# Kernel optimization log

Measured on AMD Instinct MI355X. Metric: run time of the kernel, lower is better.

Reference implementation:

```python
"""Hybrid bidirectional encoder trunk: DEPTH pre-norm residual layers over a 2-D token grid.

Even layers: one combined input projection whose columns feed two parallel head groups,
  A = grouped-query attention (per-head RMS-normalised q/k, 2-D axial rotary positions), and
  B = multi-head latent attention (low-rank q and kv latents, decoupled shared rotary key with
      the same 2-D axial rotary scheme). Their head outputs are concatenated and pass through
  one output projection.
Odd layers: C = 2-D neighbourhood attention (clamped min(8,ROWS) x 16 window, keys/values
  gathered per query, learned per-head 2-D relative position bias).
Every layer is followed by a squared-ReLU MLP. Final RMSNorm.

Inputs: x (BATCH, SEQ, D_MODEL) float32 plus per-layer parameter stacks.
Output: (BATCH, SEQ, D_MODEL).
"""
import jax, jax.numpy as jnp
from jax import lax

D_MODEL = 1024
BATCH = 4
SEQ = 8192
DEPTH = 2

GRID_W = 64
HEAD_DIM = 64
Q_BLOCK = 128
ROPE_THETA = 10000.0
EPS = 1e-6
A_HEADS = 8
A_KV_HEADS = 2
B_HEADS = 8
B_Q_RANK = 384
B_KV_RANK = 256
B_NOPE = 64
B_ROPE = 32
B_V = 64
C_HEADS = 16
C_WIN_ROWS = 8
C_WIN_COLS = 16
D_FF = 4 * D_MODEL

A_Q = A_HEADS * HEAD_DIM
A_KV = A_KV_HEADS * HEAD_DIM
EVEN_SPLITS = (A_Q, A_Q + A_KV, A_Q + 2 * A_KV, A_Q + 2 * A_KV + B_Q_RANK,
               A_Q + 2 * A_KV + B_Q_RANK + B_KV_RANK)
EVEN_IN = A_Q + 2 * A_KV + B_Q_RANK + B_KV_RANK + B_ROPE
MIX_WIDTH = A_HEADS * HEAD_DIM + B_HEADS * B_V
C_WIDTH = C_HEADS * HEAD_DIM
N_EVEN = (DEPTH + 1) // 2
N_ODD = DEPTH // 2


def rmsnorm(x, g):
    xf = x.astype(jnp.float32)
    y = xf * lax.rsqrt(jnp.mean(xf * xf, axis=-1, keepdims=True) + EPS)
    return (y * g.astype(jnp.float32)).astype(x.dtype)


def rope_1d(x, pos):
    d = x.shape[-1]
    inv = ROPE_THETA ** (-jnp.arange(0, d, 2, dtype=jnp.float32) / d)
    ang = pos[:, None] * inv[None, :]
    cos = jnp.cos(ang)[:, None, :].astype(x.dtype)
    sin = jnp.sin(ang)[:, None, :].astype(x.dtype)
    x1, x2 = jnp.split(x, 2, axis=-1)
    return jnp.concatenate([x1 * cos - x2 * sin, x2 * cos + x1 * sin], axis=-1)


def axial_rope(x, row, col):
    xr, xc = jnp.split(x, 2, axis=-1)
    return jnp.concatenate([rope_1d(xr, row), rope_1d(xc, col)], axis=-1)


def block_attention(q, k, v, scale):
    """Bidirectional softmax attention swept over 128-query blocks.
    q: (B,S,Hq,D) k: (B,S,Hkv,D) v: (B,S,Hkv,Dv) -> (B,S,Hq,Dv)."""
    b, s, hq, d = q.shape
    hkv = k.shape[2]
    g = hq // hkv
    nblk = s // Q_BLOCK
    qb = q.reshape(b, nblk, Q_BLOCK, hkv, g, d).transpose(1, 0, 3, 4, 2, 5)
    kt = k.transpose(0, 2, 1, 3)
    vt = v.transpose(0, 2, 1, 3)

    def one(qblk):
        sc = jnp.einsum('bkgqd,bksd->bkgqs', qblk, kt).astype(jnp.float32) * scale
        p = jax.nn.softmax(sc, axis=-1).astype(vt.dtype)
        return jnp.einsum('bkgqs,bksd->bkgqd', p, vt)

    o = lax.map(one, qb)
    return o.transpose(1, 0, 4, 2, 3, 5).reshape(b, s, hq, -1)


def hybrid_attention(h, w_in, a_q_norm, a_k_norm, b_q_norm, b_w_uq, b_kv_norm, b_w_ukv,
                     w_out, row, col):
    b, s, _ = h.shape
    z = h @ w_in
    qa, ka, va, cq, ckv, kr = jnp.split(z, EVEN_SPLITS, axis=-1)
    qa = axial_rope(rmsnorm(qa.reshape(b, s, A_HEADS, HEAD_DIM), a_q_norm), row, col)
    ka = axial_rope(rmsnorm(ka.reshape(b, s, A_KV_HEADS, HEAD_DIM), a_k_norm), row, col)
    va = va.reshape(b, s, A_KV_HEADS, HEAD_DIM)
    oa = block_attention(qa, ka, va, HEAD_DIM ** -0.5)
    qb = (rmsnorm(cq, b_q_norm) @ b_w_uq).reshape(b, s, B_HEADS, B_NOPE + B_ROPE)
    q_nope, q_rope = jnp.split(qb, (B_NOPE,), axis=-1)
    q_rope = axial_rope(q_rope, row, col)
    kvb = (rmsnorm(ckv, b_kv_norm) @ b_w_ukv).reshape(b, s, B_HEADS, B_NOPE + B_V)
    k_nope, vb = jnp.split(kvb, (B_NOPE,), axis=-1)
    k_rope = axial_rope(kr[:, :, None, :], row, col)
    q_full = jnp.concatenate([q_nope, q_rope], axis=-1)
    k_full = jnp.concatenate([k_nope, jnp.broadcast_to(k_rope, (b, s, B_HEADS, B_ROPE))], axis=-1)
    ob = block_attention(q_full, k_full, vb, (B_NOPE + B_ROPE) ** -0.5)
    mixed = jnp.concatenate([oa.reshape(b, s, -1), ob.reshape(b, s, -1)], axis=-1)
    return mixed @ w_out


def neighbourhood_attention(h, w_qkv, rpb, w_out):
    b, s, _ = h.shape
    rows = s // GRID_W
    wr = min(C_WIN_ROWS, rows)
    wc = C_WIN_COLS
    nblk = s // Q_BLOCK
    q, k, v = jnp.split(h @ w_qkv, 3, axis=-1)
    q = q.reshape(b, s, C_HEADS, HEAD_DIM).transpose(0, 2, 1, 3)
    k = k.reshape(b, s, C_HEADS, HEAD_DIM).transpose(0, 2, 1, 3)
    v = v.reshape(b, s, C_HEADS, HEAD_DIM).transpose(0, 2, 1, 3)
    t = jnp.arange(s, dtype=jnp.int32)
    qr, qc = t // GRID_W, t % GRID_W
    rs = jnp.clip(qr - wr // 2, 0, rows - wr)
    cs = jnp.clip(qc - wc // 2, 0, GRID_W - wc)
    kr = rs[:, None, None] + jnp.arange(wr, dtype=jnp.int32)[None, :, None]
    kc = cs[:, None, None] + jnp.arange(wc, dtype=jnp.int32)[None, None, :]
    idx = (kr * GRID_W + kc).reshape(s, wr * wc)
    ridx = jnp.broadcast_to(kr - qr[:, None, None] + (C_WIN_ROWS - 1), (s, wr, wc)).reshape(s, -1)
    cidx = jnp.broadcast_to(kc - qc[:, None, None] + (C_WIN_COLS - 1), (s, wr, wc)).reshape(s, -1)
    qbk = q.reshape(b, C_HEADS, nblk, Q_BLOCK, HEAD_DIM).transpose(2, 0, 1, 3, 4)
    blk = lambda a: a.reshape(nblk, Q_BLOCK, -1)
    scale = HEAD_DIM ** -0.5

    def one(args):
        qblk, iblk, rblk, cblk = args
        kg = jnp.take(k, iblk, axis=2)
        vg = jnp.take(v, iblk, axis=2)
        bias = rpb[:, rblk, cblk].astype(jnp.float32)
        sc = jnp.einsum('bhqd,bhqkd->bhqk', qblk, kg).astype(jnp.float32) * scale + bias[None]
        p = jax.nn.softmax(sc, axis=-1).astype(vg.dtype)
        return jnp.einsum('bhqk,bhqkd->bhqd', p, vg)

    o = lax.map(one, (qbk, blk(idx), blk(ridx), blk(cidx)))
    o = o.transpose(1, 0, 3, 2, 4).reshape(b, s, C_WIDTH)
    return o @ w_out


def sq_relu_mlp(h, w_up, w_down):
    u = jax.nn.relu(h @ w_up)
    return (u * u) @ w_down


def setup_inputs(seed: int = 0) -> dict:
    key = jax.random.key(seed)
    ks = jax.random.split(key, 20)

    def w(k, shape, fan_in):
        return jax.random.normal(k, shape, jnp.float32) * (fan_in ** -0.5)

    def gain(k, shape):
        return 1.0 + 0.05 * jax.random.normal(k, shape, jnp.float32)

    return {
        "x": jax.random.normal(ks[0], (BATCH, SEQ, D_MODEL), jnp.float32),
        "norm_mix": gain(ks[1], (DEPTH, D_MODEL)),
        "ev_w_in": w(ks[2], (N_EVEN, D_MODEL, EVEN_IN), D_MODEL),
        "ev_a_q_norm": gain(ks[3], (N_EVEN, HEAD_DIM)),
        "ev_a_k_norm": gain(ks[4], (N_EVEN, HEAD_DIM)),
        "ev_b_q_norm": gain(ks[5], (N_EVEN, B_Q_RANK)),
        "ev_b_w_uq": w(ks[6], (N_EVEN, B_Q_RANK, B_HEADS * (B_NOPE + B_ROPE)), B_Q_RANK),
        "ev_b_kv_norm": gain(ks[7], (N_EVEN, B_KV_RANK)),
        "ev_b_w_ukv": w(ks[8], (N_EVEN, B_KV_RANK, B_HEADS * (B_NOPE + B_V)), B_KV_RANK),
        "ev_w_out": w(ks[9], (N_EVEN, MIX_WIDTH, D_MODEL), MIX_WIDTH),
        "od_w_qkv": w(ks[10], (N_ODD, D_MODEL, 3 * C_WIDTH), D_MODEL),
        "od_rpb": 0.1 * jax.random.normal(ks[11], (N_ODD, C_HEADS, 2 * C_WIN_ROWS - 1, 2 * C_WIN_COLS - 1), jnp.float32),
        "od_w_out": w(ks[12], (N_ODD, C_WIDTH, D_MODEL), C_WIDTH),
        "norm_ffn": gain(ks[13], (DEPTH, D_MODEL)),
        "ffn_w_up": w(ks[14], (DEPTH, D_MODEL, D_FF), D_MODEL),
        "ffn_w_down": w(ks[15], (DEPTH, D_FF, D_MODEL), D_FF),
        "final_norm": gain(ks[16], (D_MODEL,)),
    }


def reference(x, norm_mix, ev_w_in, ev_a_q_norm, ev_a_k_norm, ev_b_q_norm, ev_b_w_uq,
              ev_b_kv_norm, ev_b_w_ukv, ev_w_out, od_w_qkv, od_rpb, od_w_out,
              norm_ffn, ffn_w_up, ffn_w_down, final_norm):
    s = x.shape[1]
    t = jnp.arange(s, dtype=jnp.int32)
    row = (t // GRID_W).astype(jnp.float32)
    col = (t % GRID_W).astype(jnp.float32)
    h = x
    for layer in range(DEPTH):
        i = layer // 2
        hn = rmsnorm(h, norm_mix[layer])
        if layer % 2 == 0:
            h = h + hybrid_attention(hn, ev_w_in[i], ev_a_q_norm[i], ev_a_k_norm[i],
                                     ev_b_q_norm[i], ev_b_w_uq[i], ev_b_kv_norm[i],
                                     ev_b_w_ukv[i], ev_w_out[i], row, col)
        else:
            h = h + neighbourhood_attention(hn, od_w_qkv[i], od_rpb[i], od_w_out[i])
        h = h + sq_relu_mlp(rmsnorm(h, norm_ffn[layer]), ffn_w_up[layer], ffn_w_down[layer])
    return rmsnorm(h, final_norm)
```

## Files before the change

### kernel.hip

```cpp
#include <hip/hip_runtime.h>
#include <hip/hip_cooperative_groups.h>
#include <cstdio>
#include <cstdint>
#include <cmath>
namespace cg = cooperative_groups;
namespace pg8 {
#define PG8_LAS __attribute__((address_space(3)))
typedef unsigned short bf16_t;
typedef short bf16x8 __attribute__((ext_vector_type(8)));
typedef float f32x4 __attribute__((ext_vector_type(4)));
typedef unsigned u32x4 __attribute__((ext_vector_type(4)));
constexpr int BM = 256, BK = 64, HALF = 128, HTB = HALF * BK * 2  , STAGE_BYTES = 8 * HTB, NXCD = 8, WGM = 8;

__host__ __device__ __forceinline__ int lds_byte(int r, int c) { const int st = (r >> 4) * 2 + (c >> 5), rr = r & 15, cc = c & 31, ob = rr * 64 + cc * 2; return st * 1024 + (ob ^ (((ob >> 9) & 1) << 5)); }
__host__ __device__ __forceinline__ void stage_rc(int b, int& R, int& C) { const int st = b / 1024, sb = b % 1024, swz = sb ^ (((sb >> 9) & 1) << 5); R = (st >> 1) * 16 + swz / 64; C = (st & 1) * 32 + (swz % 64) / 2; }
__host__ __device__ __forceinline__ int perm32(int rho) { const int n = rho >> 4, i = rho & 15; return 8 * (i >> 2) + 4 * n + (i & 3); }

struct Unit { int pm, pn; };
struct Gemm { const bf16_t* A; const bf16_t* Bt; int M, N, K; };

struct StaticOrder {
    int nM, nN, nwg, G, c, rep = 1;
    __host__ __device__ void init(int M, int N, int G_, int c_) { nM = M / BM; nN = N / BM; nwg = nM * nN; G = G_; c = c_; }
    __host__ __device__ bool next(int i, Unit& u) const {
// ... 121 lines not shown
            PG8_LDB(B0, 1, 0); PG8_LDB(B1, 1, 1); PG8_SCHED; PG8_LDA(At, 1, 0); PG8_STAGE(PG8_SA(0, 1), a2 + hstep, voffA);
            PG8_WAIT_V(8); PG8_WAIT_L(0); PG8_BAR; PG8_MMA(0, 0, At, B0); PG8_MMA(0, 1, At, B1); PG8_BAR; PG8_SCHED;
            PG8_LDA(At, 1, 1); PG8_STAGE(PG8_SB(1, 0), b3, voffB); PG8_STAGE(PG8_SB(1, 1), b3 + hstep, voffB); PG8_STAGE(PG8_SA(1, 0), a3, voffA);
            PG8_WAIT_V(8); PG8_WAIT_L(0); PG8_BAR; PG8_MMA(1, 0, At, B0); PG8_MMA(1, 1, At, B1); PG8_BAR; PG8_SCHED;
            } else {
            PG8_LDB(B0, 0, 0); PG8_SCHED; PG8_LDA(At, 0, 0); PG8_STAGE(PG8_SA(1, 1), a1 + hstep, voffA);
            PG8_WAIT_L(8); PG8_BAR; PG8_WAIT_L(0); PG8_MMA(0, 0, At, B0); PG8_BAR; PG8_SCHED;
            PG8_LDB(B1, 0, 1); PG8_STAGE(PG8_SB(0, 0), b2, voffB);
            PG8_BAR; PG8_WAIT_L(0); PG8_MMA(0, 1, At, B1); PG8_BAR;
            PG8_LDA(At, 0, 1); PG8_STAGE(PG8_SA(0, 0), a2, voffA);
            PG8_BAR; PG8_WAIT_L(0); PG8_MMA(1, 0, At, B0); PG8_BAR; PG8_SCHED;
            PG8_STAGE(PG8_SB(0, 1), b2 + hstep, voffB);
            PG8_WAIT_V(6); PG8_BAR; PG8_MMA(1, 1, At, B1); PG8_BAR;
            PG8_LDB(B0, 1, 0); PG8_SCHED; PG8_LDA(At, 1, 0); PG8_STAGE(PG8_SA(0, 1), a2 + hstep, voffA);
            PG8_WAIT_L(8); PG8_BAR; PG8_WAIT_L(0); PG8_MMA(0, 0, At, B0); PG8_BAR; PG8_SCHED;
            PG8_LDB(B1, 1, 1); PG8_STAGE(PG8_SB(1, 0), b3, voffB);
            PG8_BAR; PG8_WAIT_L(0); PG8_MMA(0, 1, At, B1); PG8_BAR;
            PG8_LDA(At, 1, 1); PG8_STAGE(PG8_SA(1, 0), a3, voffA);
            PG8_BAR; PG8_WAIT_L(0); PG8_MMA(1, 0, At, B0); PG8_BAR; PG8_SCHED;
            PG8_STAGE(PG8_SB(1, 1), b3 + hstep, voffB);
            PG8_WAIT_V(6); PG8_BAR; PG8_MMA(1, 1, At, B1); PG8_BAR;
            }
        }
        if constexpr (ALIGN_EPI) { if (wr == 0) PG8_BAR; }
        if constexpr (!Epi::AFTER_DRAIN) { E(acc, cur, wr, wc, fr, fq); S.done(cur); }
        if (!has_next) break;
#pragma unroll
        for (int a = 0; a < 2; ++a)
#pragma unroll
            for (int b = 0; b < 2; ++b)
#pragma unroll
                for (int m = 0; m < 4; ++m)
#pragma unroll
                    for (int n = 0; n < 2; ++n) acc[a][b][m][n] = (f32x4){0.f, 0.f, 0.f, 0.f};
        cur = nxt; cA = nA; cB = nB; ++ui;
        if constexpr (ALIGN_EPI) { if (wr == 1) PG8_BAR; }
    }
    PG8_WAIT_V(0);
    if constexpr (!ALIGN_EPI) { if (wr == 0) PG8_BAR; }
    PG8_BAR;
    if constexpr (Epi::AFTER_DRAIN) { E.fused(acc, cur, wr, wc, fr, fq, lds, wid, lane); S.done(cur); }
#undef PG8_SA
#undef PG8_SB
#undef PG8_STAGE
#undef PG8_LDA
#undef PG8_LDB
#undef PG8_MMA
#undef PG8_WAIT_V
#undef PG8_WAIT_L
#undef PG8_BAR
#undef PG8_SCHED
}
}
namespace att {
using bf16x8 = __attribute__((ext_vector_type(8))) short;
using s16x4 = __attribute__((ext_vector_type(4))) short;
using f32x16 = __attribute__((ext_vector_type(16))) float;
using u32x4 = __attribute__((ext_vector_type(4))) unsigned;
typedef unsigned short bf16_t;
#define ALAS __attribute__((address_space(3)))
constexpr int KSLOT = 12288, VSLOT = 8192;
constexpr int NSLOT = 4;
constexpr int L_K = 0, L_V = NSLOT * KSLOT, L_WS = L_V + NSLOT * VSLOT, L_OST = L_WS + 8 * 64 * 4, L_RPB = L_OST + 8 * 4096, L_END = L_RPB + 2048;
constexpr float THR = 8.f;
constexpr float LOG2E = 1.4426950408889634f;
struct Desc { const bf16_t *Q0, *Q1, *K0, *K1, *V; bf16_t* O; int q0p, q1p, k0p, k1p, vp, op; };

__device__ __forceinline__ int crow(int r, int hi) { return (r & 3) + 8 * (r >> 2) + 4 * hi; }
typedef float f32x2_t __attribute__((ext_vector_type(2))); typedef __bf16 bf16x2_t __attribute__((ext_vector_type(2)));
__device__ __forceinline__ unsigned cvtpk_s(float lo, float hi) { f32x2_t v = {lo, hi}; bf16x2_t b = __builtin_convertvector(v, bf16x2_t); return __builtin_bit_cast(unsigned, b); }
__device__ __forceinline__ float bf2f(short s) { return __uint_as_float(((unsigned)(unsigned short)s) << 16); }
typedef short v4i16_t __attribute__((ext_vector_type(4)));
__device__ __forceinline__ s16x4 vtr(const ALAS unsigned char* p) { return __builtin_bit_cast(s16x4, __builtin_amdgcn_ds_read_tr16_b64_v4i16((ALAS v4i16_t*)p)); }
__device__ __forceinline__ void dma16(const void* g, ALAS unsigned char* l) { __builtin_amdgcn_global_load_lds((const unsigned*)g, (ALAS unsigned*)l, 16, 0, 0); }
__device__ __forceinline__ float xhalf_max(float m) { auto rr = __builtin_amdgcn_permlane32_swap(__float_as_uint(m), __float_as_uint(m), false, false); return fmaxf(__uint_as_float(rr[0]), __uint_as_float(rr[1])); }
__device__ __forceinline__ float xhalf_sum(float m) { auto rr = __builtin_amdgcn_permlane32_swap(__float_as_uint(m), __float_as_uint(m), false, false); return __uint_as_float(rr[0]) + __uint_as_float(rr[1]); }
__device__ __forceinline__ void sincos_acc(float x, float& s, float& c) {
    const float k = rintf(x * 0.6366197723675814f);
    float r = fmaf(-k, 1.5707962513e+00f, x); r = fmaf(-k, 7.5497894159e-08f, r); r = fmaf(-k, 5.3903029534e-15f, r);
    const int q = ((int)k) & 3; const float r2 = r * r;
    const float sp = r + r * r2 * (-1.6666654611e-1f + r2 * (8.3321608736e-3f + r2 * (-1.9515295891e-4f)));
    const float cp = 1.f + r2 * (-0.5f + r2 * (4.166664568298827e-2f + r2 * (-1.388731625493765e-3f + r2 * 2.443315711809948e-5f)));
    const float s0 = (q & 1) ? cp : sp, c0 = (q & 1) ? sp : cp;
    s = (q & 2) ? -s0 : s0; c = ((q + 1) & 2) ? -c0 : c0;
}

template <int DQK, int MODE>
__device__ __forceinline__ void unit(const Desc& d, long rowbase, int q0, int tlo, int thi, const float* rpb_h, ALAS unsigned char* shm) {
    constexpr int ND = DQK / 16;
    const int tid = threadIdx.x, lane = tid & 63, r32 = lane & 31, hi = lane >> 5;
    const int wid = __builtin_amdgcn_readfirstlane(tid >> 6);
    ALAS float* wsf = (ALAS float*)(shm + L_WS) + wid * 64;
    ALAS float* rpbs = (ALAS float*)(shm + L_RPB);
    const bf16_t* ksrc0 = d.K0 + (rowbase + lane) * (long)d.k0p + wid * 8;
    const bf16_t* ksrc1 = d.K1 + (rowbase + lane) * (long)d.k1p + (wid & 3) * 8;
    const bf16_t* vsrc = d.V + (rowbase + 16 * (wid & 3) + (lane >> 2)) * (long)d.vp + (wid >> 2) * 32 + (lane & 3) * 8;
#define ATT_ISSUE_K(t, koff) do { \
        dma16(ksrc0 + (long)(t) * 64 * d.k0p, shm + L_K + (koff) + wid * 1024); \
        if (DQK == 96) { dma16(ksrc1 + (long)(t) * 64 * d.k1p, shm + L_K + (koff) + (8 + (wid & 3)) * 1024); } } while (0)
#define ATT_ISSUE_V(t, voff) dma16(vsrc + (long)(t) * 64 * d.vp, shm + L_V + (voff) + wid * 1024)
#define ATT_WAITBAR() asm volatile("s_waitcnt vmcnt(0) lgkmcnt(0)\n\ts_barrier" ::: "memory")
    ATT_ISSUE_K(tlo, 0); ATT_ISSUE_V(tlo, 0);
    if (tlo + 1 <= thi) { ATT_ISSUE_K(tlo + 1, KSLOT); ATT_ISSUE_V(tlo + 1, VSLOT); }
    if (tlo + 2 <= thi) { ATT_ISSUE_K(tlo + 2, 2 * KSLOT); ATT_ISSUE_V(tlo + 2, 2 * VSLOT); }
    const int tq = q0 + wid * 32 + r32;
    if (MODE == 1) { for (int i = tid; i < 15 * 32; i += 512) { const int dr = i >> 5, j = i & 31; rpbs[i] = (j < 31) ? rpb_h[dr * 31 + j] * LOG2E : -INFINITY; } }
    bf16x8 qr[ND];
    { const bf16_t* qp = d.Q0 + (rowbase + tq) * (long)d.q0p + hi * 8;
#pragma unroll
      for (int d0 = 0; d0 < 4; ++d0) qr[d0] = *(const bf16x8*)(qp + d0 * 16); }
    if constexpr (DQK == 96) {
        const bf16_t* qp = d.Q1 + (rowbase + tq) * (long)d.q1p + hi * 8;
#pragma unroll
        for (int dd = 0; dd < 2; ++dd) {
            const bf16x8 raw = *(const bf16x8*)(qp + dd * 16); const u32x4 w = __builtin_bit_cast(u32x4, raw); u32x4 pw;
#pragma unroll
            for (int j = 0; j < 4; ++j) pw[j] = (unsigned)__shfl_xor((int)w[j], 32);
            const bf16x8 par = __builtin_bit_cast(bf16x8, pw);
            const float pos = (dd == 0) ? (float)(tq >> 6) : (float)(tq & 63);
            float ov[8];
#pragma unroll
            for (int e = 0; e < 8; ++e) { const float inv = exp2f(-(float)e * (13.287712379549449f / 8.0f)); float s, c; sincos_acc(pos * inv, s, c);
                const float x = bf2f(raw[e]), y = bf2f(par[e]); ov[e] = hi == 0 ? x * c - y * s : x * c + y * s; }
            u32x4 o4; o4.x = cvtpk_s(ov[0], ov[1]); o4.y = cvtpk_s(ov[2], ov[3]); o4.z = cvtpk_s(ov[4], ov[5]); o4.w = cvtpk_s(ov[6], ov[7]);
            qr[4 + dd] = __builtin_bit_cast(bf16x8, o4);
        }
    }
    float mhat = 0.f, l_reg = 0.f; f32x16 o[2]; o[0] = f32x16{}; o[1] = f32x16{}; f32x16 negm = f32x16{};
    bool first = true;
    const int qrow = tq >> 6, qc = tq & 63;
    const int wrow = __builtin_amdgcn_readfirstlane(qrow);
    const int rs = min(max(wrow - 4, 0), 120);
    const int cs = min(max(qc - 8, 0), 48);
    unsigned co[32];
    if (MODE == 1) {
#pragma unroll
        for (int r = 0; r < 16; ++r) { const int kc = crow(r, hi), kc1 = kc + 32;
            co[r] = (((unsigned)(kc - cs) < 16u) ? (unsigned)(kc - qc + 15) : 31u) * 4u; co[16 + r] = (((unsigned)(kc1 - cs) < 16u) ? (unsigned)(kc1 - qc + 15) : 31u) * 4u; }
    }
    const unsigned tb_addr = (unsigned)(uintptr_t)(shm + L_RPB);
#define LDS_RD128(dst, addr, off) asm volatile("ds_read_b128 %0, %1 offset:%c2" : "=&v"(dst) : "v"(addr), "i"(off) : "memory")
#define LDS_RDTR(dst, addr, off) asm volatile("ds_read_b64_tr_b16 %0, %1 offset:%c2" : "=v"(dst) : "v"(addr), "i"(off) : "memory")
#define ATT_KRD(KOFF) do { const unsigned ka_ = kaddr0 + (unsigned)(KOFF); \
        _Pragma("unroll") for (int d0 = 0; d0 < ND; ++d0) { LDS_RD128(kf[2 * d0], ka_, d0 * 2048); LDS_RD128(kf[2 * d0 + 1], ka_, d0 * 2048 + 512); } } while (0)
#define ATT_KW2(N, A, B) asm volatile("s_waitcnt lgkmcnt(" #N ")" : "+v"(A), "+v"(B) :: "memory")
#define ATT_QK2(P0, P1, d0) do { if ((d0) == 0) { P0 = __builtin_amdgcn_mfma_f32_32x32x16_bf16(kf[0], qr[0], negm, 0, 0, 0); P1 = __builtin_amdgcn_mfma_f32_32x32x16_bf16(kf[1], qr[0], negm, 0, 0, 0); } \
            else { P0 = __builtin_amdgcn_mfma_f32_32x32x16_bf16(kf[2 * (d0)], qr[d0], P0, 0, 0, 0); P1 = __builtin_amdgcn_mfma_f32_32x32x16_bf16(kf[2 * (d0) + 1], qr[d0], P1, 0, 0, 0); } } while (0)
#define ATT_QKM(P0, P1) do { if constexpr (ND == 4) { \
            ATT_KW2(6, kf[0], kf[1]); ATT_QK2(P0, P1, 0); ATT_KW2(4, kf[2], kf[3]); ATT_QK2(P0, P1, 1); ATT_KW2(2, kf[4], kf[5]); ATT_QK2(P0, P1, 2); ATT_KW2(0, kf[6], kf[7]); ATT_QK2(P0, P1, 3); } \
        else { ATT_KW2(10, kf[0], kf[1]); ATT_QK2(P0, P1, 0); ATT_KW2(8, kf[2], kf[3]); ATT_QK2(P0, P1, 1); ATT_KW2(6, kf[4], kf[5]); ATT_QK2(P0, P1, 2); ATT_KW2(4, kf[6], kf[7]); ATT_QK2(P0, P1, 3); \
               ATT_KW2(2, kf[8 % (2 * ND)], kf[9 % (2 * ND)]); ATT_QK2(P0, P1, 4 % ND); ATT_KW2(0, kf[10 % (2 * ND)], kf[11 % (2 * ND)]); ATT_QK2(P0, P1, 5 % ND); } } while (0)
#define ATT_VRD(VOFF) do { const unsigned va_ = vaddr0 + (unsigned)(VOFF); \
        _Pragma("unroll") for (int kg = 0; kg < 4; ++kg) _Pragma("unroll") for (int dh = 0; dh < 2; ++dh) { \
            LDS_RDTR(vf[(kg * 2 + dh) * 2], va_, dh * 4096 + kg * 1024); LDS_RDTR(vf[(kg * 2 + dh) * 2 + 1], va_, dh * 4096 + kg * 1024 + 512); } } while (0)
#define ATT_VWAIT() asm volatile("s_waitcnt lgkmcnt(0)" : "+v"(vf[0]), "+v"(vf[1]), "+v"(vf[2]), "+v"(vf[3]), "+v"(vf[4]), "+v"(vf[5]), "+v"(vf[6]), "+v"(vf[7]), "+v"(vf[8]), "+v"(vf[9]), "+v"(vf[10]), "+v"(vf[11]), "+v"(vf[12]), "+v"(vf[13]), "+v"(vf[14]), "+v"(vf[15]) :: "memory")
#define ATT_VF(kg, dh) ((bf16x8){vf[((kg) * 2 + (dh)) * 2][0], vf[((kg) * 2 + (dh)) * 2][1], vf[((kg) * 2 + (dh)) * 2][2], vf[((kg) * 2 + (dh)) * 2][3], vf[((kg) * 2 + (dh)) * 2 + 1][0], vf[((kg) * 2 + (dh)) * 2 + 1][1], vf[((kg) * 2 + (dh)) * 2 + 1][2], vf[((kg) * 2 + (dh)) * 2 + 1][3]})
#define ATT_ACTIVE(t) ((MODE == 0) || ((t) >= rs && (t) <= rs + 7))
    const unsigned kaddr0 = (unsigned)(uintptr_t)(shm + L_K) + hi * 1024 + r32 * 16;
    const unsigned vaddr0 = (unsigned)(uintptr_t)(shm + L_V) + ((lane >> 4) & 1) * 32 + (lane & 3) * 8 + (4 * hi + ((lane & 15) >> 2)) * 64;
    bf16x8 kf[2 * ND]; s16x4 vf[16];
    f32x16 p0 = f32x16{}, p1 = f32x16{};
    ATT_WAITBAR();
    for (int t = tlo; t <= thi; ++t) {
        const int buf = (t - tlo) & 3;
        if (t + 3 <= thi) { ATT_ISSUE_K(t + 3, ((buf + 3) & 3) * KSLOT); ATT_ISSUE_V(t + 3, ((buf + 3) & 3) * VSLOT); }
        const bool act = ATT_ACTIVE(t);
        if (act) { ATT_KRD(buf * KSLOT); ATT_QKM(p0, p1); if (MODE == 0) ATT_VRD(buf * VSLOT); }
        __builtin_amdgcn_sched_barrier(0);
        if (act) {
            if (MODE == 1) {
                const unsigned ra = tb_addr + (unsigned)(t - wrow + 7) * 128u;
                float bb[32];
#define NA_RD(k) do { _Pragma("unroll") for (int e = 8 * (k); e < 8 * (k) + 8; ++e) asm volatile("ds_read_b32 %0, %1" : "=v"(bb[e]) : "v"(co[e] + ra) : "memory"); } while (0)
#define NA_WAIT(N, k) asm volatile("s_waitcnt lgkmcnt(" #N ")" : "+v"(bb[8 * (k)]), "+v"(bb[8 * (k) + 1]), "+v"(bb[8 * (k) + 2]), "+v"(bb[8 * (k) + 3]), "+v"(bb[8 * (k) + 4]), "+v"(bb[8 * (k) + 5]), "+v"(bb[8 * (k) + 6]), "+v"(bb[8 * (k) + 7]) :: "memory")
                NA_RD(0); NA_RD(1); NA_WAIT(8, 0);
#pragma unroll
                for (int e = 0; e < 8; ++e) p0[e] += bb[e];
                NA_RD(2); NA_WAIT(8, 1);
#pragma unroll
                for (int e = 8; e < 16; ++e) p0[e] += bb[e];
                NA_RD(3); NA_WAIT(8, 2);
#pragma unroll
                for (int e = 0; e < 8; ++e) p1[e] += bb[16 + e];
                NA_WAIT(0, 3);
#pragma unroll
                for (int e = 8; e < 16; ++e) p1[e] += bb[16 + e];
#undef NA_RD
#undef NA_WAIT
                ATT_VRD(buf * VSLOT);
            }
            float rm0 = fmaxf(fmaxf(p0[0], p0[1]), p0[2]), rm1 = fmaxf(fmaxf(p1[0], p1[1]), p1[2]), rm2 = fmaxf(fmaxf(p0[3], p0[4]), p0[5]), rm3 = fmaxf(fmaxf(p1[3], p1[4]), p1[5]);
#pragma unroll
            for (int r = 6; r < 16; r += 2) { rm0 = fmaxf(fmaxf(rm0, p0[r]), p0[r + 1]); rm1 = fmaxf(fmaxf(rm1, p1[r]), p1[r + 1]); }
            float rm = fmaxf(fmaxf(rm0, rm1), fmaxf(rm2, rm3));
            rm = xhalf_max(rm);
            if (first || __any(rm > THR)) {
                const float dl = first ? rm : fmaxf(rm, 0.f);
                mhat += dl;
#pragma unroll
                for (int r = 0; r < 16; ++r) { p0[r] -= dl; p1[r] -= dl; negm[r] = -mhat; }
                if (!first) { const float f = exp2f(-dl); l_reg *= f; if (hi == 0) wsf[r32] = f;
#pragma unroll
                    for (int r = 0; r < 16; ++r) { const float fr_ = wsf[crow(r, hi)]; o[0][r] *= fr_; o[1][r] *= fr_; } }
                first = false;
            }
            u32x4 pw[4];
            float sa0 = 0.f, sa1 = 0.f, sa2 = 0.f, sa3 = 0.f;
#pragma unroll
            for (int r = 0; r < 16; r += 4) { p0[r] = __builtin_amdgcn_exp2f(p0[r]); p0[r + 1] = __builtin_amdgcn_exp2f(p0[r + 1]); p0[r + 2] = __builtin_amdgcn_exp2f(p0[r + 2]); p0[r + 3] = __builtin_amdgcn_exp2f(p0[r + 3]);
                sa0 += p0[r]; sa1 += p0[r + 1]; sa2 += p0[r + 2]; sa3 += p0[r + 3]; }
#pragma unroll
            for (int j = 0; j < 4; ++j) { pw[0][j] = cvtpk_s(p0[2 * j], p0[2 * j + 1]); pw[1][j] = cvtpk_s(p0[8 + 2 * j], p0[8 + 2 * j + 1]); }
            ATT_VWAIT();
#pragma unroll
            for (int kg = 0; kg < 2; ++kg)
#pragma unroll
                for (int dh = 0; dh < 2; ++dh) o[dh] = __builtin_amdgcn_mfma_f32_32x32x16_bf16(__builtin_bit_cast(bf16x8, pw[kg]), ATT_VF(kg, dh), o[dh], 0, 0, 0);
            __builtin_amdgcn_sched_barrier(0);
#pragma unroll
            for (int r = 0; r < 16; r += 4) { p1[r] = __builtin_amdgcn_exp2f(p1[r]); p1[r + 1] = __builtin_amdgcn_exp2f(p1[r + 1]); p1[r + 2] = __builtin_amdgcn_exp2f(p1[r + 2]); p1[r + 3] = __builtin_amdgcn_exp2f(p1[r + 3]);
                sa0 += p1[r]; sa1 += p1[r + 1]; sa2 += p1[r + 2]; sa3 += p1[r + 3]; }
            l_reg += (sa0 + sa1) + (sa2 + sa3);
#pragma unroll
            for (int j = 0; j < 4; ++j) { pw[2][j] = cvtpk_s(p1[2 * j], p1[2 * j + 1]); pw[3][j] = cvtpk_s(p1[8 + 2 * j], p1[8 + 2 * j + 1]); }
#pragma unroll
            for (int kg = 2; kg < 4; ++kg)
#pragma unroll
                for (int dh = 0; dh < 2; ++dh) o[dh] = __builtin_amdgcn_mfma_f32_32x32x16_bf16(__builtin_bit_cast(bf16x8, pw[kg]), ATT_VF(kg, dh), o[dh], 0, 0, 0);
        }
        if (t + 3 <= thi) { if constexpr (DQK == 96) asm volatile("s_waitcnt vmcnt(6) lgkmcnt(0)\n\ts_barrier" ::: "memory"); else asm volatile("s_waitcnt vmcnt(4) lgkmcnt(0)\n\ts_barrier" ::: "memory"); }
        else ATT_WAITBAR();
    }
#undef LDS_RD128
#undef LDS_RDTR
#undef ATT_KRD
#undef ATT_KW2
#undef ATT_QK2
#undef ATT_QKM
#undef ATT_VRD
#undef ATT_VWAIT
#undef ATT_VF
#undef ATT_QK
#undef ATT_ACTIVE
    l_reg = xhalf_sum(l_reg);
    if (hi == 0) wsf[32 + r32] = l_reg;
    float rli[16];
#pragma unroll
    for (int r = 0; r < 16; ++r) rli[r] = 1.0f / wsf[32 + crow(r, hi)];
    bf16_t* Ow = d.O + (rowbase + q0 + wid * 32) * (long)d.op;
    { ALAS bf16_t* stg = (ALAS bf16_t*)(shm + L_OST) + wid * 2048;
#pragma unroll
      for (int r = 0; r < 16; ++r) { const int orow = crow(r, hi);
#pragma unroll
          for (int dh = 0; dh < 2; ++dh) stg[orow * 64 + dh * 32 + r32] = (bf16_t)(cvtpk_s(o[dh][r] * rli[r], 0.f) & 0xffffu); }
      asm volatile("s_waitcnt lgkmcnt(0)" ::: "memory");
#pragma unroll
      for (int i = 0; i < 4; ++i) { const int row = i * 8 + (lane >> 3), ch = lane & 7; const u32x4 v = *(const ALAS u32x4*)(stg + row * 64 + ch * 8); *(u32x4*)(Ow + (long)row * d.op + ch * 8) = v; } }
    asm volatile("s_waitcnt lgkmcnt(0)\n\ts_barrier" ::: "memory");
#undef ATT_ISSUE_K
#undef ATT_ISSUE_V
#undef ATT_WAITBAR
}
}

constexpr int NWAVES = 8;
constexpr int M = 32768, D = 1024, SEQ = 8192, NB = 4, FF = 4096, NIN = 1440, NINP = 1536;
constexpr size_t MiB = 1u << 20;
constexpr size_t WS_PART = 2 * MiB;
constexpr size_t WS_WIN = 18 * MiB, WS_WUQ = 21 * MiB, WS_WUKV = 22 * MiB, WS_WO0 = 23 * MiB, WS_WUP0 = 25 * MiB, WS_WDN0 = 33 * MiB;
constexpr size_t WS_WQKV = 41 * MiB, WS_WO1 = 47 * MiB, WS_WUP1 = 49 * MiB, WS_WDN1 = 57 * MiB;
constexpr size_t WS_HB = 66 * MiB;
constexpr size_t WS_U = 130 * MiB;
constexpr size_t WS_Z = 130 * MiB, WS_MIX = 130 * MiB, WS_QA = 226 * MiB, WS_KA = 258 * MiB, WS_VA = 266 * MiB, WS_CQ = 274 * MiB, WS_CKV = 298 * MiB, WS_KR = 314 * MiB, WS_QB = 316 * MiB, WS_KVB = 386 * MiB;
constexpr size_t WS_QKV = 130 * MiB, WS_O1 = 322 * MiB;
constexpr size_t WS_END = 450 * MiB;
constexpr int LDS_BYTES = 135168;
static_assert(att::L_END <= 131072, "attention LDS");

#define LAS __attribute__((address_space(3)))
typedef unsigned short bf16;
typedef unsigned v4u __attribute__((ext_vector_type(4)));
typedef float f32x4 __attribute__((ext_vector_type(4)));
#define LDS_WAIT() asm volatile("s_waitcnt lgkmcnt(0)" ::: "memory")

__device__ __forceinline__ float wave_sum(float v) {
#pragma unroll
    for (int o = 1; o < 64; o <<= 1) v += __shfl_xor(v, o);
    return v;
}
__device__ __forceinline__ unsigned pk2(float lo, float hi) { return pg8::cvt_pk_bf16(lo, hi); }
__device__ __forceinline__ void transpose_item(const float* W, const float* gain, int K, int N, bf16* WT, LAS float* scr, int item, int lane) {
    const int nblk = N / 32, kb = item / nblk, nb = item % nblk, k0 = 64 * kb, n0 = 32 * nb;
#pragma unroll 8
    for (int i = 0; i < 32; ++i) { const int kk = 2 * i + (lane >> 5); const float g = gain ? gain[k0 + kk] : 1.f; scr[kk * 33 + (lane & 31)] = W[(size_t)(k0 + kk) * N + n0 + (lane & 31)] * g; }
    LDS_WAIT(); asm volatile("" ::: "memory");
    const int c = lane & 7;
#pragma unroll
    for (int j = 0; j < 4; ++j) { const int n = (lane >> 3) + 8 * j; const LAS float* s = scr + (8 * c) * 33 + n;
        v4u o; o.x = pk2(s[0 * 33], s[1 * 33]); o.y = pk2(s[2 * 33], s[3 * 33]); o.z = pk2(s[4 * 33], s[5 * 33]); o.w = pk2(s[6 * 33], s[7 * 33]);
        *(v4u*)(WT + (size_t)(n0 + n) * K + k0 + 8 * c) = o; }
    LDS_WAIT(); asm volatile("" ::: "memory");
}

struct Args { const float* in[17]; float* out; unsigned char* ws; int ph_lo, ph_hi; };

__device__ __forceinline__ void ld8(const bf16* p, float (&v)[8]) { const v4u w = *(const v4u*)p;
#pragma unroll
    for (int j = 0; j < 4; ++j) { v[2 * j] = __uint_as_float(w[j] << 16); v[2 * j + 1] = __uint_as_float(w[j] & 0xffff0000u); } }
__device__ __forceinline__ void st8(bf16* p, const float (&v)[8]) { v4u o; o.x = pk2(v[0], v[1]); o.y = pk2(v[2], v[3]); o.z = pk2(v[4], v[5]); o.w = pk2(v[6], v[7]); *(v4u*)p = o; }

__device__ __forceinline__ void head_norm_rope(float (&v)[8], const float* gain, int j, float prow, float pcol, float scale) {
    float ss = 0.f;
#pragma unroll
    for (int e = 0; e < 8; ++e) ss += v[e] * v[e];
    ss += __shfl_xor(ss, 1); ss += __shfl_xor(ss, 2); ss += __shfl_xor(ss, 4);
    const float rstd = 1.0f / sqrtf(ss * (1.0f / 64.0f) + pg8::NORM_EPS);
    const float pos = (j < 4) ? prow : pcol;
#pragma unroll
    for (int e = 0; e < 8; ++e) {
        const float y = v[e] * rstd * gain[j * 8 + e]; const float py = __shfl_xor(y, 2);
        const int i = (j & 1) * 8 + e; const float inv = exp2f(-(float)i * (13.287712379549449f / 16.0f)); float s, c; att::sincos_acc(pos * inv, s, c);
        v[e] = (((j & 2) == 0) ? y * c - py * s : y * c + py * s) * scale;
    }
}

__global__ void __launch_bounds__(NWAVES * 64, 2) fwd_kernel(Args args) {
    extern __shared__ __attribute__((aligned(16))) unsigned char lds[];
    cg::grid_group grid = cg::this_grid();
    LAS unsigned char* L = (LAS unsigned char*)lds;
    const int tid = threadIdx.x, lane = tid & 63, wave = __builtin_amdgcn_readfirstlane(tid >> 6);
    const int G = gridDim.x; const int bx = blockIdx.x;
    const int vcu = (G % 8 == 0) ? (bx % 8) * (G / 8) + bx / 8 : bx;
    const int gw = vcu * NWAVES + wave, NGW = G * NWAVES;
    unsigned char* ws = args.ws;
    const float* x = args.in[0]; float* out = args.out;
    float* PART = (float*)(ws + WS_PART);
#define PARTN(k) (PART + (size_t)(k) * M * 16)
    bf16 *HB = (bf16*)(ws + WS_HB), *U = (bf16*)(ws + WS_U), *Z = (bf16*)(ws + WS_Z), *MIX = (bf16*)(ws + WS_MIX);
    bf16 *QA = (bf16*)(ws + WS_QA), *KA = (bf16*)(ws + WS_KA), *VA = (bf16*)(ws + WS_VA), *CQ = (bf16*)(ws + WS_CQ), *CKV = (bf16*)(ws + WS_CKV), *KR = (bf16*)(ws + WS_KR);
    bf16 *QB = (bf16*)(ws + WS_QB), *KVB = (bf16*)(ws + WS_KVB), *QKV = (bf16*)(ws + WS_QKV), *O1 = (bf16*)(ws + WS_O1);
    bf16 *WIN = (bf16*)(ws + WS_WIN), *WUQ = (bf16*)(ws + WS_WUQ), *WUKV = (bf16*)(ws + WS_WUKV), *WO0 = (bf16*)(ws + WS_WO0), *WUP0 = (bf16*)(ws + WS_WUP0), *WDN0 = (bf16*)(ws + WS_WDN0);
    bf16 *WQKV = (bf16*)(ws + WS_WQKV), *WO1 = (bf16*)(ws + WS_WO1), *WUP1 = (bf16*)(ws + WS_WUP1), *WDN1 = (bf16*)(ws + WS_WDN1);
    const int lo = args.ph_lo, hi = args.ph_hi;
#ifndef PROBE_PHASE
#define PROBE_PHASE -1
#endif
#define IN(k) (lo <= (k) && (k) < hi)
#define REPS(k) ((PROBE_PHASE == (k)) ? 2 : 1)
#define SEAM(k) do { if (IN(k) && IN((k) + 1)) grid.sync(); } while (0)
    constexpr float C2A = 0.125f * att::LOG2E;
    constexpr float C2B = 0.10206207261596577f * att::LOG2E;

    if (IN(0)) {
        LAS float* scr = (LAS float*)(L + wave * 16384);
        constexpr int I0 = 16 * 45, I1 = 6 * 24, I2 = 4 * 32, I3 = 16 * 32, I4 = 16 * 128, I5 = 64 * 32, I6 = 16 * 96, I7 = 16 * 32, I8 = I4, I9 = I5;
        constexpr int NITEMS = I0 + I1 + I2 + I3 + I4 + I5 + I6 + I7 + I8 + I9;
        for (int it = gw; it < NITEMS; it += NGW) {
            int r = it;
            if (r < I0) { transpose_item(args.in[2], args.in[1], D, NIN, WIN, scr, r, lane); continue; } r -= I0;
            if (r < I1) { transpose_item(args.in[6], args.in[5], 384, 768, WUQ, scr, r, lane); continue; } r -= I1;
            if (r < I2) { transpose_item(args.in[8], args.in[7], 256, 1024, WUKV, scr, r, lane); continue; } r -= I2;
            if (r < I3) { transpose_item(args.in[9], nullptr, D, D, WO0, scr, r, lane); continue; } r -= I3;
            if (r < I4) { transpose_item(args.in[14], args.in[13], D, FF, WUP0, scr, r, lane); continue; } r -= I4;
            if (r < I5) { transpose_item(args.in[15], nullptr, FF, D, WDN0, scr, r, lane); continue; } r -= I5;
            if (r < I6) { transpose_item(args.in[10], args.in[1] + D, D, 3 * D, WQKV, scr, r, lane); continue; } r -= I6;
            if (r < I7) { transpose_item(args.in[12], nullptr, D, D, WO1, scr, r, lane); continue; } r -= I7;
            if (r < I8) { transpose_item(args.in[14] + (size_t)D * FF, args.in[13] + D, D, FF, WUP1, scr, r, lane); continue; } r -= I8;
            transpose_item(args.in[15] + (size_t)FF * D, nullptr, FF, D, WDN1, scr, r, lane);
        }
        { v4u* p = (v4u*)(WIN + (size_t)NIN * D); const int n16 = (NINP - NIN) * D * 2 / 16; for (int i = bx * 512 + tid; i < n16; i += G * 512) p[i] = (v4u){0u, 0u, 0u, 0u}; }
        for (int m = gw; m < M; m += NGW) {
            const f32x4* xr = (const f32x4*)(x + (size_t)m * D) + lane; f32x4 v[4]; float s = 0.f;
#pragma unroll
            for (int j = 0; j < 4; ++j) { v[j] = xr[64 * j]; s += (v[j].x * v[j].x + v[j].y * v[j].y) + (v[j].z * v[j].z + v[j].w * v[j].w); }
            s = wave_sum(s);
            unsigned long long* o8 = (unsigned long long*)(HB + (size_t)m * D) + lane;
#pragma unroll
            for (int j = 0; j < 4; ++j) o8[64 * j] = (unsigned long long)pk2(v[j].x, v[j].y) | ((unsigned long long)pk2(v[j].z, v[j].w) << 32);
            if (lane < 16) PARTN(0)[(size_t)m * 16 + lane] = (lane == 0) ? s : 0.f;
        }
    }
    SEAM(0);
    if (IN(1)) {
        pg8::Gemm g{HB, WIN, M, NINP, D}; pg8::StaticOrder S; S.init(M, NINP, G, bx); S.rep = REPS(1);
        pg8::EpiScale<0> E{Z, NINP, PARTN(0), 1.0f / D, 0, 1.f};
        pg8::gemm_phase<pg8::EpiScale<0>, pg8::StaticOrder, true, true>(L, g, S, E);
    }
    SEAM(1);
    if (IN(2)) {
        const float* gq = args.in[3]; const float* gk = args.in[4];
        for (int m = gw; m < M; m += NGW) {
            const bf16* zr = Z + (size_t)m * NINP; const int t = m & (SEQ - 1); const float prow = (float)(t >> 6), pcol = (float)(t & 63); const int j = lane & 7;
            float v1[8], v2[8], v3[8];
            ld8(zr + lane * 8, v1); ld8(zr + 512 + lane * 8, v2); ld8(zr + 1024 + lane * 8, v3);
            float ss2 = 0.f, ss3 = 0.f;
#pragma unroll
            for (int e = 0; e < 8; ++e) { ss2 += v2[e] * v2[e]; ss3 += v3[e] * v3[e]; }
            const float s_cq = wave_sum((lane >= 32 ? ss2 : 0.f) + (lane < 16 ? ss3 : 0.f));
            const float s_ckv = wave_sum((lane >= 16 && lane < 48) ? ss3 : 0.f);
            const float r_cq = 1.0f / sqrtf(s_cq * (1.0f / 384.0f) + pg8::NORM_EPS), r_ckv = 1.0f / sqrtf(s_ckv * (1.0f / 256.0f) + pg8::NORM_EPS);
            head_norm_rope(v1, gq, j, prow, pcol, C2A);
            st8(QA + (size_t)m * 512 + lane * 8, v1);
            float k2[8];
#pragma unroll
            for (int e = 0; e < 8; ++e) k2[e] = v2[e];
            head_norm_rope(k2, gk, j, prow, pcol, 1.f);
            float kr8[8];
            { const int jj = lane & 3; const float pos = (jj < 2) ? prow : pcol;
#pragma unroll
              for (int e = 0; e < 8; ++e) { const float y = v3[e], py = __shfl_xor(y, 1); const float inv = exp2f(-(float)e * (13.287712379549449f / 8.0f)); float s, c; att::sincos_acc(pos * inv, s, c);
                  kr8[e] = ((jj & 1) == 0) ? y * c - py * s : y * c + py * s; } }
            if (lane < 16) st8(KA + (size_t)m * 128 + lane * 8, k2);
            else if (lane < 32) st8(VA + (size_t)m * 128 + (lane - 16) * 8, v2);
            else { float c8[8];
#pragma unroll
                for (int e = 0; e < 8; ++e) c8[e] = v2[e] * r_cq;
                st8(CQ + (size_t)m * 384 + (lane - 32) * 8, c8); }
            if (lane < 16) { float c8[8];
#pragma unroll
                for (int e = 0; e < 8; ++e) c8[e] = v3[e] * r_cq;
                st8(CQ + (size_t)m * 384 + 256 + lane * 8, c8); }
            else if (lane < 48) { float c8[8];
#pragma unroll
                for (int e = 0; e < 8; ++e) c8[e] = v3[e] * r_ckv;
                st8(CKV + (size_t)m * 256 + (lane - 16) * 8, c8); }
            else if (lane < 52) st8(KR + (size_t)m * 32 + (lane - 48) * 8, kr8);
        }
    }
    SEAM(2);
    if (IN(3)) {
        { pg8::Gemm g{CQ, WUQ, M, 768, 384}; pg8::StaticOrder S; S.init(M, 768, G, bx);
          pg8::EpiScale<0> E{QB, 768, nullptr, 0.f, 3, C2B};
          pg8::gemm_phase<pg8::EpiScale<0>, pg8::StaticOrder, true, true>(L, g, S, E); }
        { pg8::Gemm g{CKV, WUKV, M, 1024, 256}; pg8::StaticOrder S; S.init(M, 1024, G, bx);
          pg8::EpiScale<0> E{KVB, 1024, nullptr, 0.f, 0, 1.f};
          pg8::gemm_phase<pg8::EpiScale<0>, pg8::StaticOrder, true, true>(L, g, S, E); }
    }
    SEAM(3);
    if (IN(4)) {
        for (int uu = vcu; uu < 2048 * REPS(4); uu += G) { const int u = uu & 2047;
            const int pair = u >> 5, qb = u & 31; const int typ = (pair >> 3) & 1; const int idx = (pair >> 4) * 8 + (pair & 7); const int b = idx >> 3, h = idx & 7;
            const long rowbase = (long)b * SEQ;
            if (typ == 0) { att::Desc d{QA + h * 64, nullptr, KA + (h >> 2) * 64, nullptr, VA + (h >> 2) * 64, MIX + h * 64, 512, 0, 128, 0, 128, 1024};
                att::unit<64, 0>(d, rowbase, qb * 256, 0, SEQ / 64 - 1, nullptr, L); }
            else { att::Desc d{QB + h * 96, QB + h * 96 + 64, KVB + h * 128, KR, KVB + h * 128 + 64, MIX + 512 + h * 64, 768, 768, 1024, 32, 1024, 1024};
                att::unit<96, 0>(d, rowbase, qb * 256, 0, SEQ / 64 - 1, nullptr, L); }
        }
    }
    SEAM(4);
    if (IN(5)) {
        pg8::Gemm g{MIX, WO0, M, D, D}; pg8::StaticOrder S; S.init(M, D, G, bx); S.rep = REPS(5);
        pg8::EpiRes E{x, out, HB, PARTN(1), D};
        pg8::gemm_phase<pg8::EpiRes, pg8::StaticOrder, true, true>(L, g, S, E);
    }
    SEAM(5);
    if (IN(6)) {
        pg8::Gemm g{HB, WUP0, M, FF, D}; pg8::StaticOrder S; S.init(M, FF, G, bx); S.rep = REPS(6);
        pg8::EpiScale<1> E{U, FF, PARTN(1), 1.0f / D, 0, 1.f};
        pg8::gemm_phase<pg8::EpiScale<1>, pg8::StaticOrder, true, true>(L, g, S, E);
    }
    SEAM(6);
    if (IN(7)) {
        pg8::Gemm g{U, WDN0, M, D, FF}; pg8::StaticOrder S; S.init(M, D, G, bx);
        pg8::EpiRes E{out, out, HB, PARTN(2), D};
        pg8::gemm_phase<pg8::EpiRes, pg8::StaticOrder, true, true>(L, g, S, E);
    }
    SEAM(7);
    if (IN(8)) {
        pg8::Gemm g{HB, WQKV, M, 3 * D, D}; pg8::StaticOrder S; S.init(M, 3 * D, G, bx); S.rep = REPS(8);
        pg8::EpiScale<0> E{QKV, 3 * D, PARTN(2), 1.0f / D, 4, C2A, M};
        pg8::gemm_phase<pg8::EpiScale<0>, pg8::StaticOrder, true, true>(L, g, S, E);
    }
    SEAM(8);
    if (IN(9)) {
        for (int uu = vcu; uu < 2048 * REPS(9); uu += G) { const int u = uu & 2047;
            const int pair = u >> 5, qb = u & 31; const int b = pair >> 4, h = pair & 15;
            const int R0 = qb * 4; const int tlo = min(max(R0 - 4, 0), 120), thi = min(max(R0 + 3 - 4, 0), 120) + 7;
            att::Desc d{QKV + (size_t)h * M * 64, nullptr, QKV + (size_t)(16 + h) * M * 64, nullptr, QKV + (size_t)(32 + h) * M * 64, O1 + h * 64, 64, 0, 64, 0, 64, D};
            att::unit<64, 1>(d, (long)b * SEQ, qb * 256, tlo, thi, args.in[11] + h * 465, L);
        }
    }
    SEAM(9);
    if (IN(10)) {
        pg8::Gemm g{O1, WO1, M, D, D}; pg8::StaticOrder S; S.init(M, D, G, bx);
        pg8::EpiRes E{out, out, HB, PARTN(3), D};
        pg8::gemm_phase<pg8::EpiRes, pg8::StaticOrder, true, true>(L, g, S, E);
    }
    SEAM(10);
    if (IN(11)) {
        pg8::Gemm g{HB, WUP1, M, FF, D}; pg8::StaticOrder S; S.init(M, FF, G, bx);
        pg8::EpiScale<1> E{U, FF, PARTN(3), 1.0f / D, 0, 1.f};
        pg8::gemm_phase<pg8::EpiScale<1>, pg8::StaticOrder, true, true>(L, g, S, E);
    }
    SEAM(11);
    if (IN(12)) {
        pg8::Gemm g{U, WDN1, M, D, FF}; pg8::StaticOrder S; S.init(M, D, G, bx);
        pg8::EpiRes E{out, out, HB, PARTN(4), D};
        pg8::gemm_phase<pg8::EpiRes, pg8::StaticOrder, true, true>(L, g, S, E);
    }
    SEAM(12);
    if (IN(13)) {
        const float* gf = args.in[16];
        for (int m = gw; m < M; m += NGW) {
            f32x4* xr = (f32x4*)(out + (size_t)m * D) + lane; const f32x4* pp = (const f32x4*)(PARTN(4) + (size_t)m * 16);
            const f32x4 a = pp[0], b = pp[1], c = pp[2], d4 = pp[3];
            const float s = ((a[0] + a[1]) + (a[2] + a[3])) + ((b[0] + b[1]) + (b[2] + b[3])) + ((c[0] + c[1]) + (c[2] + c[3])) + ((d4[0] + d4[1]) + (d4[2] + d4[3]));
            const float rstd = 1.0f / sqrtf(s * (1.0f / D) + pg8::NORM_EPS);
#pragma unroll
            for (int j = 0; j < 4; ++j) { const f32x4 v = xr[64 * j]; const f32x4 gg = ((const f32x4*)gf)[lane + 64 * j]; xr[64 * j] = v * rstd * gg; }
        }
    }
#undef IN
#undef SEAM
}

#ifndef MK_PER_PHASE
#define MK_PER_PHASE 0
#endif
extern "C" void kernel_launch(void* const* d_in, const int* in_sizes, int n_in, void* d_out, int out_size, void* d_ws, size_t ws_size, hipStream_t stream) {
    static int grid = 0;
    if (grid == 0) {
        if (n_in != 17 || in_sizes[0] != M * D || out_size != M * D || ws_size < WS_END) { fprintf(stderr, "kernel_launch: unexpected shapes / workspace (n_in %d, in0 %d, out %d, ws %zu)\n", n_in, n_in > 0 ? in_sizes[0] : -1, out_size, ws_size); grid = -1; return; }
        int dev = 0, cus = 0, per_cu = 0;
        if (hipGetDevice(&dev) != hipSuccess || hipDeviceGetAttribute(&cus, hipDeviceAttributeMultiprocessorCount, dev) != hipSuccess) { grid = -1; return; }
        if (hipFuncSetAttribute((const void*)fwd_kernel, hipFuncAttributeMaxDynamicSharedMemorySize, LDS_BYTES) != hipSuccess) { fprintf(stderr, "kernel_launch: hipFuncSetAttribute failed\n"); grid = -1; return; }
        if (hipOccupancyMaxActiveBlocksPerMultiprocessor(&per_cu, (const void*)fwd_kernel, NWAVES * 64, LDS_BYTES) != hipSuccess || per_cu < 1) { fprintf(stderr, "kernel_launch: occupancy query says %d\n", per_cu); per_cu = 1; }
        (void)hipGetLastError();
        grid = cus * per_cu;
        fprintf(stderr, "kernel_launch: grid %d (cus %d x %d)\n", grid, cus, per_cu);
    }
    if (grid < 0) return;
    Args a{};
    for (int i = 0; i < 17; ++i) a.in[i] = (const float*)d_in[i];
    a.out = (float*)d_out; a.ws = (unsigned char*)d_ws;
#if MK_PER_PHASE
    for (int p = 0; p < 14; ++p) { a.ph_lo = p; a.ph_hi = p + 1; hipLaunchKernelGGL(fwd_kernel, dim3(grid), dim3(NWAVES * 64), LDS_BYTES, stream, a); }
#else
    a.ph_lo = 0; a.ph_hi = 14;
    void* kargs[] = {&a};
    hipError_t e = hipLaunchCooperativeKernel((const void*)fwd_kernel, dim3(grid), dim3(NWAVES * 64), kargs, LDS_BYTES, stream);
    if (e != hipSuccess) fprintf(stderr, "cooperative launch failed: %s (grid %d)\n", hipGetErrorString(e), grid);
#endif
}
```

Before: 3.782 ms.

## Replace cooperative grid.sync with hierarchical per-XCD atomic barrier between phases

Replaces grid-wide cooperative-group syncs at phase seams with a two-level barrier: workgroups first arrive on a per-XCD counter, then one leader per XCD arrives on a top-level counter and releases its local group via a generation word. The first seam still uses grid.sync to publish arrival counts and zero the barrier words. The aim is to cut the latency and contention of the many grid barriers in the persistent kernel. In exchange it adds spin loops with a timeout escape and relies on the hardware XCC id register and workspace memory at a fixed offset, which carries correctness risk if counts are wrong or the timeout fires.

```diff
diff --git a/kernel.hip b/kernel.hip
--- a/kernel.hip
+++ b/kernel.hip
@@ -447,6 +447,74 @@
     LDS_WAIT(); asm volatile("" ::: "memory");
 }
 
+#define XB_TMO      128
+#define XB_XCNT(j)  (256  + 64 * (j))
+#define XB_XSUB(j)  (1280 + 64 * (j))
+#define XB_XGEN(j)  (2304 + 64 * (j))
+#define XB_TOP      3328
+#define XB_TOPGEN   3392
+#define XCD_BAR_WORDS 3456
+#define XB_SPIN_CAP (1u << 18)
+
+__device__ __forceinline__ unsigned xb_ld(unsigned* p)              { return __hip_atomic_load(p, __ATOMIC_RELAXED, __HIP_MEMORY_SCOPE_AGENT); }
+__device__ __forceinline__ unsigned xb_add(unsigned* p, unsigned v) { return __hip_atomic_fetch_add(p, v, __ATOMIC_RELAXED, __HIP_MEMORY_SCOPE_AGENT); }
+__device__ __forceinline__ unsigned xb_xcc_id() { return (unsigned)__builtin_amdgcn_s_getreg((3 << 11) | 20) & 0xFu; }
+#define XB_SPIN(cond, bar) do { unsigned _sp = 0; while (cond) { __builtin_amdgcn_s_sleep(1); \
+    if ((++_sp & 255u) == 0u) { if (xb_ld(&(bar)[XB_TMO])) break; if (_sp > XB_SPIN_CAP) { atomicAdd(&(bar)[XB_TMO], 1u); break; } } } } while (0)
+
+struct XcdBarrier {
+    unsigned* bar; unsigned x;
+    volatile LAS unsigned* st;
+};
+
+__device__ __forceinline__ XcdBarrier xcd_barrier_post(unsigned* bar, volatile LAS unsigned* st) {
+    XcdBarrier b; b.bar = bar; b.x = xb_xcc_id(); b.st = st;
+    if (threadIdx.x == 0) (void)xb_add(&bar[XB_XCNT(b.x)], 1u);
+    return b;
+}
+__device__ __forceinline__ void xcd_barrier_complete(unsigned* bar, unsigned x, unsigned& nloc, unsigned& nx) {
+    const unsigned G = gridDim.x * gridDim.y * gridDim.z;
+    unsigned sum, cnt, mine, sp = 0u;
+    for (;;) {
+        sum = 0u; cnt = 0u; mine = 0u;
+#pragma unroll
+        for (unsigned j = 0; j < 16; ++j) { const unsigned c = xb_ld(&bar[XB_XCNT(j)]); sum += c; cnt += (c > 0u) ? 1u : 0u; mine = (j == x) ? c : mine; }
+        if (sum == G) break;
+        __builtin_amdgcn_s_sleep(1);
+        if ((++sp & 255u) == 0u) { if (xb_ld(&bar[XB_TMO])) break; if (sp > XB_SPIN_CAP) { atomicAdd(&bar[XB_TMO], 1u); break; } }
+    }
+    nloc = mine > 0u ? mine : 1u; nx = cnt > 0u ? cnt : 1u;
+}
+
+__device__ __forceinline__ void xcd_barrier(const XcdBarrier& b) {
+    asm volatile("s_waitcnt vmcnt(0)" ::: "memory");
+    __syncthreads();
+    if (threadIdx.x == 0) {
+        unsigned* bar = b.bar;
+        __builtin_amdgcn_s_waitcnt(0);
+        unsigned nloc = b.st[0], nx = b.st[1];
+        if (nloc == 0u) { xcd_barrier_complete(bar, b.x, nloc, nx); b.st[0] = nloc; b.st[1] = nx; }
+        const unsigned old = xb_add(&bar[XB_XSUB(b.x)], 1u);
+        const unsigned gen = old / nloc;
+        if (old + 1u == (gen + 1u) * nloc) {
+            __builtin_amdgcn_fence(__ATOMIC_RELEASE, "agent");
+            asm volatile("s_waitcnt vmcnt(0)" ::: "memory");
+            const unsigned og = xb_add(&bar[XB_TOP], 1u);
+            const unsigned tg = og / nx;
+            if (og + 1u == (tg + 1u) * nx) xb_add(&bar[XB_TOPGEN], 1u);
+            else XB_SPIN(xb_ld(&bar[XB_TOPGEN]) == tg, bar);
+            __builtin_amdgcn_fence(__ATOMIC_ACQUIRE, "agent");
+            xb_add(&bar[XB_XGEN(b.x)], 1u);
+            asm volatile("s_waitcnt vmcnt(0)" ::: "memory");
+        } else {
+            XB_SPIN(xb_ld(&bar[XB_XGEN(b.x)]) == gen, bar);
+            __builtin_amdgcn_fence(__ATOMIC_ACQUIRE, "agent");
+            asm volatile("s_waitcnt vmcnt(0)" ::: "memory");
+        }
+    }
+    __syncthreads();
+}
+
 struct Args { const float* in[17]; float* out; unsigned char* ws; int ph_lo, ph_hi; };
 
 __device__ __forceinline__ void ld8(const bf16* p, float (&v)[8]) { const v4u w = *(const v4u*)p;
@@ -487,16 +555,22 @@
     bf16 *WIN = (bf16*)(ws + WS_WIN), *WUQ = (bf16*)(ws + WS_WUQ), *WUKV = (bf16*)(ws + WS_WUKV), *WO0 = (bf16*)(ws + WS_WO0), *WUP0 = (bf16*)(ws + WS_WUP0), *WDN0 = (bf16*)(ws + WS_WDN0);
     bf16 *WQKV = (bf16*)(ws + WS_WQKV), *WO1 = (bf16*)(ws + WS_WO1), *WUP1 = (bf16*)(ws + WS_WUP1), *WDN1 = (bf16*)(ws + WS_WDN1);
     const int lo = args.ph_lo, hi = args.ph_hi;
+    volatile LAS unsigned* MISC = (volatile LAS unsigned*)(L + 131072);
+    if (tid < 2) MISC[tid] = 0u;
+    __syncthreads();
+    unsigned* BARW = (unsigned*)(ws + 8192);
+    XcdBarrier xbar; xbar.bar = BARW; xbar.x = 0; xbar.st = MISC;
 #ifndef PROBE_PHASE
 #define PROBE_PHASE -1
 #endif
 #define IN(k) (lo <= (k) && (k) < hi)
 #define REPS(k) ((PROBE_PHASE == (k)) ? 2 : 1)
-#define SEAM(k) do { if (IN(k) && IN((k) + 1)) grid.sync(); } while (0)
+#define SEAM(k) do { if (IN(k) && IN((k) + 1)) { if ((k) == 0) { grid.sync(); xbar = xcd_barrier_post(BARW, MISC); } else xcd_barrier(xbar); } } while (0)
     constexpr float C2A = 0.125f * att::LOG2E;
     constexpr float C2B = 0.10206207261596577f * att::LOG2E;
 
     if (IN(0)) {
+        if (bx == 0) for (int i = tid; i < XCD_BAR_WORDS; i += NWAVES * 64) BARW[i] = 0u;
         LAS float* scr = (LAS float*)(L + wave * 16384);
         constexpr int I0 = 16 * 45, I1 = 6 * 24, I2 = 4 * 32, I3 = 16 * 32, I4 = 16 * 128, I5 = 64 * 32, I6 = 16 * 96, I7 = 16 * 32, I8 = I4, I9 = I5;
         constexpr int NITEMS = I0 + I1 + I2 + I3 + I4 + I5 + I6 + I7 + I8 + I9;
```

Result: faster. 3.537 ms (-6.5%).
